# Optimization experiments

Hardware: AMD Instinct MI355X
Metric: run time of the kernel (lower is better)

Reference implementation:

```python
"""Hybrid decoder trunk: DEPTH layers, each with parallel head groups (Hymba-style).

Every layer:
  h   = RMSNorm(x)
  P   = h @ W_in                      one combined projection, columns split into
                                      [q | k | v | gate_B | gate_C | conv_in]
  A   = differential attention (8 heads, QK-norm, shared T5 relative bias)
  Cv  = gate_B * causal_depthwise_conv3(gate_C * conv_in)   (short gated conv)
  x   = x + concat([A, Cv]) @ W_out   one shared output projection
  x   = x + (relu(RMSNorm(x) @ W_up) ** 2) @ W_down         squared-ReLU MLP

Inputs:  x (BATCH, SEQ, D_MODEL) float32 plus per-layer stacked weights.
Output:  (BATCH, SEQ, D_MODEL).
"""
import math
import jax, jax.numpy as jnp
from jax import lax

D_MODEL = 2048
BATCH = 4
SEQ = 2048
DEPTH = 4

ATTN_WIDTH = D_MODEL // 2
CONV_WIDTH = D_MODEL - ATTN_WIDTH
N_HEADS = 8
HEAD_DV = ATTN_WIDTH // N_HEADS
HEAD_DK = HEAD_DV // 2
CONV_K = 3
D_FF = 4 * D_MODEL
NUM_BUCKETS = 32
MAX_DISTANCE = 128
MAX_EXACT = NUM_BUCKETS // 2
Q_BLOCK = 128
EPS = 1e-6
NEG = -1e30
PROJ_WIDTH = 3 * ATTN_WIDTH + 3 * CONV_WIDTH


def _rmsnorm(x, g):
    x32 = x.astype(jnp.float32)
    y = x32 * lax.rsqrt(jnp.mean(x32 * x32, axis=-1, keepdims=True) + EPS)
    return (y * g.astype(jnp.float32)).astype(x.dtype)


def _relative_bucket(dist):
    n = jnp.maximum(dist, 0)
    is_small = n < MAX_EXACT
    nf = jnp.maximum(n, MAX_EXACT).astype(jnp.float32)
    large = MAX_EXACT + (jnp.log(nf / MAX_EXACT) / math.log(MAX_DISTANCE / MAX_EXACT)
                         * (NUM_BUCKETS - MAX_EXACT)).astype(jnp.int32)
    large = jnp.minimum(large, NUM_BUCKETS - 1)
    return jnp.where(is_small, n, large)


def _diff_attention(q, k, v, lam, rel_bias):
    B, S, H, _, dk = q.shape
    dv = v.shape[-1]
    nblk = S // Q_BLOCK
    k_pos = jnp.arange(S, dtype=jnp.int32)
    scale = dk ** -0.5

    def block(args):
        qb, start = args
        q_pos = start + jnp.arange(Q_BLOCK, dtype=jnp.int32)
        dist = q_pos[:, None] - k_pos[None, :]
        bias = jnp.take(rel_bias, _relative_bucket(dist), axis=0)
        bias = bias.reshape(Q_BLOCK, S, H, 2).transpose(2, 3, 0, 1).astype(jnp.float32)
        s = jnp.einsum('bqhmd,bkhmd->bhmqk', qb, k).astype(jnp.float32) * scale + bias
        s = jnp.where(dist >= 0, s, NEG)
        p = jax.nn.softmax(s, axis=-1)
        p = p[:, :, 0] - lam * p[:, :, 1]
        return jnp.einsum('bhqk,bkhd->bqhd', p.astype(v.dtype), v)

    qb = q.reshape(B, nblk, Q_BLOCK, H, 2, dk).transpose(1, 0, 2, 3, 4, 5)
    starts = jnp.arange(nblk, dtype=jnp.int32) * Q_BLOCK
    out = lax.map(block, (qb, starts))
    return out.transpose(1, 0, 2, 3, 4).reshape(B, S, H, dv)


def _short_conv(u, w):
    S = u.shape[1]
    up = jnp.pad(u, ((0, 0), (CONV_K - 1, 0), (0, 0)))
    return sum(w[i] * up[:, i:i + S] for i in range(CONV_K))


def setup_inputs(seed: int = 0) -> dict:
    key = jax.random.key(seed)
    ks = jax.random.split(key, 16)
    f32 = jnp.float32

    def nrm(k, shape, scale):
        return jax.random.normal(k, shape, f32) * scale

    def gain(k, shape):
        return 1.0 + 0.02 * jax.random.normal(k, shape, f32)

    return {
        "x": nrm(ks[0], (BATCH, SEQ, D_MODEL), 1.0),
        "w_in": nrm(ks[1], (DEPTH, D_MODEL, PROJ_WIDTH), D_MODEL ** -0.5),
        "w_out": nrm(ks[2], (DEPTH, ATTN_WIDTH + CONV_WIDTH, D_MODEL), (ATTN_WIDTH + CONV_WIDTH) ** -0.5),
        "conv_w": nrm(ks[3], (DEPTH, CONV_K, CONV_WIDTH), CONV_K ** -0.5),
        "q_norm_g": gain(ks[4], (DEPTH, HEAD_DK)),
        "k_norm_g": gain(ks[5], (DEPTH, HEAD_DK)),
        "lambda_q1": nrm(ks[6], (DEPTH, HEAD_DK), 0.1),
        "lambda_k1": nrm(ks[7], (DEPTH, HEAD_DK), 0.1),
        "lambda_q2": nrm(ks[8], (DEPTH, HEAD_DK), 0.1),
        "lambda_k2": nrm(ks[9], (DEPTH, HEAD_DK), 0.1),
        "subln_g": gain(ks[10], (DEPTH, HEAD_DV)),
        "attn_norm_g": gain(ks[11], (DEPTH, D_MODEL)),
        "mlp_norm_g": gain(ks[12], (DEPTH, D_MODEL)),
        "w_up": nrm(ks[13], (DEPTH, D_MODEL, D_FF), D_MODEL ** -0.5),
        "w_down": nrm(ks[14], (DEPTH, D_FF, D_MODEL), D_FF ** -0.5),
        "rel_bias": nrm(ks[15], (NUM_BUCKETS, 2 * N_HEADS), 0.5),
    }


def reference(x, w_in, w_out, conv_w, q_norm_g, k_norm_g, lambda_q1, lambda_k1,
              lambda_q2, lambda_k2, subln_g, attn_norm_g, mlp_norm_g, w_up, w_down,
              rel_bias):
    B, S, _ = x.shape
    splits = [ATTN_WIDTH, 2 * ATTN_WIDTH, 3 * ATTN_WIDTH,
              3 * ATTN_WIDTH + CONV_WIDTH, 3 * ATTN_WIDTH + 2 * CONV_WIDTH]
    for l in range(DEPTH):
        h = _rmsnorm(x, attn_norm_g[l])
        proj = h @ w_in[l]
        q, k, v, gate_b, gate_c, conv_in = jnp.split(proj, splits, axis=-1)

        q = _rmsnorm(q.reshape(B, S, N_HEADS, 2, HEAD_DK), q_norm_g[l])
        k = _rmsnorm(k.reshape(B, S, N_HEADS, 2, HEAD_DK), k_norm_g[l])
        v = v.reshape(B, S, N_HEADS, HEAD_DV)
        lam_init = 0.8 - 0.6 * math.exp(-0.3 * l)
        lam = (jnp.exp(jnp.sum(lambda_q1[l].astype(jnp.float32) * lambda_k1[l].astype(jnp.float32)))
               - jnp.exp(jnp.sum(lambda_q2[l].astype(jnp.float32) * lambda_k2[l].astype(jnp.float32)))
               + lam_init)
        attn = _diff_attention(q, k, v, lam, rel_bias)
        attn = (_rmsnorm(attn, subln_g[l]) * (1.0 - lam_init)).reshape(B, S, ATTN_WIDTH)

        conv = gate_b * _short_conv(gate_c * conv_in, conv_w[l])

        x = x + jnp.concatenate([attn, conv.astype(attn.dtype)], axis=-1) @ w_out[l]

        hm = _rmsnorm(x, mlp_norm_g[l]) @ w_up[l]
        x = x + jnp.square(jax.nn.relu(hm)) @ w_down[l]
    return x
```

## Files before the change

### kernel.hip

```cpp
#include <hip/hip_runtime.h>
#include <hip/hip_bf16.h>
#include <hip/hip_cooperative_groups.h>
#include <cstdio>
#include <cstdint>
#include <cmath>
namespace cg = cooperative_groups;
namespace pg8 {
#define PG8_LAS __attribute__((address_space(3)))
typedef unsigned short bf16_t;
typedef short bf16x8 __attribute__((ext_vector_type(8)));
typedef float f32x4 __attribute__((ext_vector_type(4)));
typedef unsigned u32x4 __attribute__((ext_vector_type(4)));
constexpr int BM = 256, BK = 64, HALF = 128, HTB = HALF * BK * 2  , STAGE_BYTES = 8 * HTB, NXCD = 8, WGM = 8;

__host__ __device__ __forceinline__ int lds_byte(int r, int c) { const int st = (r >> 4) * 2 + (c >> 5), rr = r & 15, cc = c & 31, ob = rr * 64 + cc * 2; return st * 1024 + (ob ^ (((ob >> 9) & 1) << 5)); }
__host__ __device__ __forceinline__ void stage_rc(int b, int& R, int& C) { const int st = b / 1024, sb = b % 1024, swz = sb ^ (((sb >> 9) & 1) << 5); R = (st >> 1) * 16 + swz / 64; C = (st & 1) * 32 + (swz % 64) / 2; }
__host__ __device__ __forceinline__ int perm32(int rho) { const int n = rho >> 4, i = rho & 15; return 8 * (i >> 2) + 4 * n + (i & 3); }

struct Unit { int pm, pn; };
struct Gemm { const bf16_t* A; const bf16_t* Bt; int M, N, K; int a_blocked; };

struct StaticOrder {
    int nM, nN, nwg, G, c;
    __host__ __device__ void init(int M, int N, int G_, int c_) { nM = M / BM; nN = N / BM; nwg = nM * nN; G = G_; c = c_; }
    __host__ __device__ bool next(int i, Unit& u) const {
        const long L = (long)i * G + c; if (L >= nwg) return false;
        int wgid = (int)L; { const int q = nwg / NXCD, r = nwg % NXCD, xcd = wgid % NXCD, off = wgid / NXCD; wgid = (xcd < r ? xcd * (q + 1) : r * (q + 1) + (xcd - r) * q) + off; }
        const int nig = WGM * nN, gid = wgid / nig, fm = gid * WGM, gsz = (nM - fm) < WGM ? (nM - fm) : WGM;
        u.pm = fm + ((wgid % nig) % gsz); u.pn = (wgid % nig) / gsz; return true;
    }
    __device__ __forceinline__ void a_ready(const Unit&) const {}
    __device__ __forceinline__ void done(const Unit&) const {}
};

__device__ __forceinline__ unsigned cvt_pk_bf16(float lo, float hi) { unsigned r; asm volatile("v_cvt_pk_bf16_f32 %0, %1, %2" : "=v"(r) : "v"(lo), "v"(hi)); return r; }
typedef float f32x2 __attribute__((ext_vector_type(2)));
constexpr float RMS_EPS = 1e-6f;
constexpr float QC2 = 0.125f * 1.4426950408889634f;
typedef unsigned u32x2e __attribute__((ext_vector_type(2)));
__device__ __forceinline__ float row_rstd(const float* ssq, int row) {
    const f32x4* p = (const f32x4*)(ssq + (size_t)row * 32); f32x4 a = p[0];
#pragma unroll
    for (int i = 1; i < 8; ++i) a = a + p[i];
    return 1.0f / sqrtf(((a[0] + a[1]) + (a[2] + a[3])) * (1.0f / 2048.0f) + RMS_EPS);
}
__device__ __forceinline__ void zero_acc(f32x4 (&acc)[2][2][4][2]) {
#pragma unroll
    for (int a = 0; a < 2; ++a)
#pragma unroll
        for (int b = 0; b < 2; ++b)
#pragma unroll
            for (int m = 0; m < 4; ++m)
#pragma unroll
                for (int n = 0; n < 2; ++n) acc[a][b][m][n] = (f32x4){0.f, 0.f, 0.f, 0.f};
}
__device__ __forceinline__ void rows_rstd(float (&rs)[2][4], const float* ssq, int row0, int fq) {
    f32x4 pa[2][4], pb[2][4];
#pragma unroll
    for (int ai = 0; ai < 2; ++ai)
#pragma unroll
        for (int m = 0; m < 4; ++m) { const f32x4* p = (const f32x4*)(ssq + (size_t)(row0 + ai * HALF + m * 16) * 32 + 8 * fq); pa[ai][m] = p[0]; pb[ai][m] = p[1]; }
#pragma unroll
    for (int ai = 0; ai < 2; ++ai)
#pragma unroll
        for (int m = 0; m < 4; ++m) { const f32x4 a = pa[ai][m] + pb[ai][m]; float t = (a[0] + a[1]) + (a[2] + a[3]);
            t += __shfl_xor(t, 16); t += __shfl_xor(t, 32); rs[ai][m] = 1.0f / sqrtf(t * (1.0f / 2048.0f) + RMS_EPS); }
}
struct RsState { f32x4 ra, rb; int pm; };
struct NoState { int pm; };
struct EpiProj {
    typedef RsState State; static constexpr int KR = 1;
    static constexpr bool PERM = true, AFTER_DRAIN = false;
    bf16_t* O; const float* ssq; const float* qg; const float* kg; int ldc; bf16_t* KH; bf16_t* VH;
    __device__ __forceinline__ void init(f32x4 (&acc)[2][2][4][2], State& st, const Unit& u, int wr, int, int fr, int fq) const { zero_acc(acc);
        if (st.pm != u.pm) { float t[2][4]; rows_rstd(t, ssq, u.pm * BM + wr * 64 + fr, fq); st.ra = (f32x4){t[0][0], t[0][1], t[0][2], t[0][3]}; st.rb = (f32x4){t[1][0], t[1][1], t[1][2], t[1][3]}; st.pm = u.pm; } }
    __device__ __forceinline__ void operator()(const f32x4 (&acc)[2][2][4][2], const State& st, const Unit& u, int wr, int wc, int fr, int fq) const {
        const int row0 = u.pm * BM + wr * 64 + fr, col0 = u.pn * BM + wc * 64 + 8 * fq;
        const float rsv[2][4] = {{st.ra[0], st.ra[1], st.ra[2], st.ra[3]}, {st.rb[0], st.rb[1], st.rb[2], st.rb[3]}};
        const bool qk = u.pn < 8, isq = u.pn < 4;
        f32x4 g[2][2];
#pragma unroll
        for (int bj = 0; bj < 2; ++bj)
#pragma unroll
            for (int n = 0; n < 2; ++n) { g[bj][n] = (f32x4){1.f, 1.f, 1.f, 1.f};
                if (qk) { g[bj][n] = *(const f32x4*)((isq ? qg : kg) + 32 * bj + 8 * fq + 4 * n); if (isq) g[bj][n] = g[bj][n] * QC2; } }
#pragma unroll
        for (int ai = 0; ai < 2; ++ai)
#pragma unroll
            for (int m = 0; m < 4; ++m) { const int row = row0 + ai * HALF + m * 16;
                const float rs = rsv[ai][m];
                f32x4 v[2][2];
#pragma unroll
                for (int bj = 0; bj < 2; ++bj)
#pragma unroll
                    for (int n = 0; n < 2; ++n) v[bj][n] = acc[ai][bj][m][n] * rs;
                if (qk) { float s = 0.f;
#pragma unroll
                    for (int bj = 0; bj < 2; ++bj)
#pragma unroll
                        for (int n = 0; n < 2; ++n) { const f32x4 x = v[bj][n]; s += (x[0] * x[0] + x[1] * x[1]) + (x[2] * x[2] + x[3] * x[3]); }
                    s += __shfl_xor(s, 16); s += __shfl_xor(s, 32);
                    const float r = 1.0f / sqrtf(s * (1.0f / 64.0f) + RMS_EPS);
#pragma unroll
                    for (int bj = 0; bj < 2; ++bj)
#pragma unroll
                        for (int n = 0; n < 2; ++n) v[bj][n] = v[bj][n] * r * g[bj][n]; }
                if (u.pn >= 16) {
                    const f32x4 q0 = v[0][0] * v[1][0], q1 = v[0][1] * v[1][1];
                    u32x4 w; w.x = cvt_pk_bf16(q0[0], q0[1]); w.y = cvt_pk_bf16(q0[2], q0[3]); w.z = cvt_pk_bf16(q1[0], q1[1]); w.w = cvt_pk_bf16(q1[2], q1[3]);
                    *(u32x4*)(O + (size_t)row * ldc + 4096 + (u.pn - 16) * 128 + wc * 32 + 8 * fq) = w;
                } else {
                bf16_t* rowp = O + (size_t)row * ldc + col0;
                if (u.pn >= 4 && u.pn < 12) { const int c = (u.pn & 3) * 256 + wc * 64 + 8 * fq; rowp = (u.pn < 8 ? KH : VH) + ((size_t)((row >> 11) * 8 + (c >> 7)) * 2048 + (row & 2047)) * 128 + (c & 127); }
#pragma unroll
                for (int bj = 0; bj < 2; ++bj) { u32x4 w; w.x = cvt_pk_bf16(v[bj][0][0], v[bj][0][1]); w.y = cvt_pk_bf16(v[bj][0][2], v[bj][0][3]); w.z = cvt_pk_bf16(v[bj][1][0], v[bj][1][1]); w.w = cvt_pk_bf16(v[bj][1][2], v[bj][1][3]);
                    *(u32x4*)(rowp + 32 * bj) = w; } } }
    }
};
struct EpiUp {
    typedef RsState State; static constexpr int KR = 1;
    static constexpr bool PERM = true, AFTER_DRAIN = false;
    bf16_t* O; const float* ssq; int ldc;
    __device__ __forceinline__ void init(f32x4 (&acc)[2][2][4][2], State& st, const Unit& u, int wr, int, int fr, int fq) const { zero_acc(acc);
        if (st.pm != u.pm) { float t[2][4]; rows_rstd(t, ssq, u.pm * BM + wr * 64 + fr, fq); st.ra = (f32x4){t[0][0], t[0][1], t[0][2], t[0][3]}; st.rb = (f32x4){t[1][0], t[1][1], t[1][2], t[1][3]}; st.pm = u.pm; } }
    __device__ __forceinline__ void operator()(const f32x4 (&acc)[2][2][4][2], const State& st, const Unit& u, int wr, int wc, int fr, int fq) const {
        const int row0 = u.pm * BM + wr * 64 + fr, col0 = u.pn * BM + wc * 32 + 8 * fq;
        const float rsv[2][4] = {{st.ra[0], st.ra[1], st.ra[2], st.ra[3]}, {st.rb[0], st.rb[1], st.rb[2], st.rb[3]}};
#pragma unroll
        for (int ai = 0; ai < 2; ++ai)
#pragma unroll
            for (int m = 0; m < 4; ++m) { const int row = row0 + ai * HALF + m * 16;
                const float rs = rsv[ai][m];
                bf16_t* rowp = O + ((size_t)(row >> 8) * (ldc >> 6) * 256 + (row & 255)) * 64;
#pragma unroll
                for (int bj = 0; bj < 2; ++bj) { f32x4 v0 = acc[ai][bj][m][0] * rs, v1 = acc[ai][bj][m][1] * rs;
#pragma unroll
                    for (int e = 0; e < 4; ++e) { const float a = fmaxf(v0[e], 0.f), b = fmaxf(v1[e], 0.f); v0[e] = a * a; v1[e] = b * b; }
                    u32x4 w; w.x = cvt_pk_bf16(v0[0], v0[1]); w.y = cvt_pk_bf16(v0[2], v0[3]); w.z = cvt_pk_bf16(v1[0], v1[1]); w.w = cvt_pk_bf16(v1[2], v1[3]);
                    { const int col = col0 + bj * HALF; *(u32x4*)(rowp + (size_t)(col >> 6) * (256 * 64) + (col & 63)) = w; } } }
    }
};
struct EpiResid {
    typedef NoState State; static constexpr int KR = 1;
    static constexpr bool PERM = true, AFTER_DRAIN = false;
    const float* xin_f; float* xout_f; bf16_t* xb; float* ssq; int ldc;
    __device__ __forceinline__ size_t xb_off(int row, int col) const { return ((size_t)(row >> 8) * (ldc >> 6) + (col >> 6)) * (256 * 64) + (size_t)(row & 255) * 64 + (col & 63); }
    __device__ __forceinline__ void init(f32x4 (&acc)[2][2][4][2], State&, const Unit& u, int wr, int wc, int fr, int fq) const {
        const int row0 = u.pm * BM + wr * 64 + fr, col0 = u.pn * BM + wc * 32 + 8 * fq;
        if (xin_f) {
#pragma unroll
            for (int ai = 0; ai < 2; ++ai)
#pragma unroll
                for (int m = 0; m < 4; ++m) { const size_t off = (size_t)(row0 + ai * HALF + m * 16) * ldc + col0;
#pragma unroll
                    for (int bj = 0; bj < 2; ++bj)
#pragma unroll
                        for (int n = 0; n < 2; ++n) acc[ai][bj][m][n] = *(const f32x4*)(xin_f + off + bj * HALF + n * 4); }
        } else {
#pragma unroll
            for (int ai = 0; ai < 2; ++ai)
#pragma unroll
                for (int m = 0; m < 4; ++m) { const size_t off = (size_t)(row0 + ai * HALF + m * 16) * ldc + col0;
#pragma unroll
                    for (int bj = 0; bj < 2; ++bj) { const u32x4 w = *(const u32x4*)(xb + xb_off(row0 + ai * HALF + m * 16, col0 + bj * HALF));
                        acc[ai][bj][m][0] = (f32x4){__uint_as_float(w.x << 16), __uint_as_float(w.x & 0xffff0000u), __uint_as_float(w.y << 16), __uint_as_float(w.y & 0xffff0000u)};
                        acc[ai][bj][m][1] = (f32x4){__uint_as_float(w.z << 16), __uint_as_float(w.z & 0xffff0000u), __uint_as_float(w.w << 16), __uint_as_float(w.w & 0xffff0000u)}; } }
        }
    }
    __device__ __forceinline__ void operator()(const f32x4 (&acc)[2][2][4][2], const State&, const Unit& u, int wr, int wc, int fr, int fq) const {
        const int row0 = u.pm * BM + wr * 64 + fr, col0 = u.pn * BM + wc * 32 + 8 * fq;
        if (xout_f) {
#pragma unroll
            for (int ai = 0; ai < 2; ++ai)
#pragma unroll
                for (int m = 0; m < 4; ++m) { const size_t off = (size_t)(row0 + ai * HALF + m * 16) * ldc + col0;
#pragma unroll
                    for (int bj = 0; bj < 2; ++bj)
#pragma unroll
                        for (int n = 0; n < 2; ++n) *(f32x4*)(xout_f + off + bj * HALF + n * 4) = acc[ai][bj][m][n]; }
        } else {
#pragma unroll
            for (int ai = 0; ai < 2; ++ai)
#pragma unroll
                for (int m = 0; m < 4; ++m) { const int row = row0 + ai * HALF + m * 16; const size_t off = (size_t)row * ldc + col0; float ss = 0.f;
#pragma unroll
                    for (int bj = 0; bj < 2; ++bj) { const f32x4 v0 = acc[ai][bj][m][0], v1 = acc[ai][bj][m][1];
                        u32x4 w; w.x = cvt_pk_bf16(v0[0], v0[1]); w.y = cvt_pk_bf16(v0[2], v0[3]); w.z = cvt_pk_bf16(v1[0], v1[1]); w.w = cvt_pk_bf16(v1[2], v1[3]);
                        *(u32x4*)(xb + xb_off(row, col0 + bj * HALF)) = w;
                        ss += ((v0[0] * v0[0] + v0[1] * v0[1]) + (v0[2] * v0[2] + v0[3] * v0[3])) + ((v1[0] * v1[0] + v1[1] * v1[1]) + (v1[2] * v1[2] + v1[3] * v1[3])); }
                    ss += __shfl_xor(ss, 16); ss += __shfl_xor(ss, 32);
                    if (fq == 0) ssq[(size_t)row * 32 + u.pn * 4 + wc] = ss; }
        }
    }
};
#ifndef KREP
#define KREP 1
#endif
template <class Epi, class Sched, bool ALIGN_EPI = false, bool SP2 = false>
__device__ __forceinline__ void gemm_phase(PG8_LAS unsigned char* lds, const Gemm g, const Sched& S, const Epi& E) {
    int tid_ = threadIdx.x; asm volatile("" : "+v"(tid_));
    const int tid = tid_, wid = __builtin_amdgcn_readfirstlane(tid >> 6), lane = tid & 63, wr = wid >> 2, wc = wid & 3, fr = lane & 15, fq = lane >> 4;
    const int K = g.K, nt = K / BK;
    constexpr int KR = (KREP == 2) ? 2 : Epi::KR;
    const int Ka = g.a_blocked ? BK : g.K;
    unsigned voffA[2], voffB[2];
#pragma unroll
    for (int i = 0; i < 2; ++i) { int R, C; stage_rc(tid * 16 + i * 8192, R, C); const int Rb = Epi::PERM ? ((R & ~31) + perm32(R & 31)) : R;
        voffA[i] = (unsigned)(R * Ka + C) * 2u; voffB[i] = (unsigned)(Rb * BK + C) * 2u; }
    const size_t kstep = (size_t)(BK * 2);
    const size_t hstep = (size_t)HALF * K * 2;
    const size_t kstepB = (size_t)(BM * BK * 2), hstepB = (size_t)(HALF * BK * 2);
    const size_t kstepA = g.a_blocked ? (size_t)(BM * BK * 2) : kstep, hstepA = g.a_blocked ? (size_t)(HALF * BK * 2) : hstep;
    const size_t tstep = 2 * hstep;
    const unsigned ldsw = (unsigned)wid * 1024u;
    const int aoff = lds_byte(wr * 64 + fr, fq * 8), boff = lds_byte(wc * 32 + fr, fq * 8);
#define PG8_SA(b, h) (((b) * 2 + (h)) * HTB)
#define PG8_SB(b, h) ((4 + (b) * 2 + (h)) * HTB)
#define PG8_STAGE(bufoff, gbase, voff) do { _Pragma("unroll") for (int _i = 0; _i < 2; ++_i) \
        __builtin_amdgcn_global_load_lds((const unsigned*)((const char*)(gbase) + (voff)[_i]), (PG8_LAS unsigned*)(lds + (bufoff) + ldsw + _i * 8192), 16, 0, 0); } while (0)
#define PG8_LDA(dst, b, h) do { _Pragma("unroll") for (int m = 0; m < 4; ++m) _Pragma("unroll") for (int k = 0; k < 2; ++k) dst[m][k] = *(const PG8_LAS bf16x8*)(lds + PG8_SA(b, h) + aoff + m * 2048 + k * 1024); } while (0)
#define PG8_LDB(dst, b, h) do { _Pragma("unroll") for (int n = 0; n < 2; ++n) _Pragma("unroll") for (int k = 0; k < 2; ++k) dst[n][k] = *(const PG8_LAS bf16x8*)(lds + PG8_SB(b, h) + boff + n * 2048 + k * 1024); } while (0)
#define PG8_MMA(ai, bj, At, Bt) do { __builtin_amdgcn_s_setprio(1); _Pragma("unroll") for (int m = 0; m < 4; ++m) _Pragma("unroll") for (int n = 0; n < 2; ++n) _Pragma("unroll") for (int k = 0; k < 2; ++k) \
        acc[ai][bj][m][n] = __builtin_amdgcn_mfma_f32_16x16x32_bf16(Bt[n][k], At[m][k], acc[ai][bj][m][n], 0, 0, 0); __builtin_amdgcn_s_setprio(0); } while (0)
#define PG8_WAIT_V(n) asm volatile("s_waitcnt vmcnt(" #n ")" ::: "memory")
#define PG8_WAIT_L(n) asm volatile("s_waitcnt lgkmcnt(" #n ")" ::: "memory")
#define PG8_BAR __builtin_amdgcn_s_barrier()
#define PG8_SCHED __builtin_amdgcn_sched_barrier(0)
    Unit cur, nxt; int ui = 0;
    if (!S.next(0, cur)) return;
    f32x4 acc[2][2][4][2];
    typename Epi::State est; est.pm = -1;
    E.init(acc, est, cur, wr, wc, fr, fq);
    bf16x8 At[4][2], B0[2][2], B1[2][2];
    const char* cA = (const char*)g.A + (size_t)cur.pm * tstep; const char* cB = (const char*)g.Bt + (size_t)cur.pn * tstep;
    S.a_ready(cur);
    if constexpr (SP2) {
        PG8_STAGE(PG8_SB(0, 0), cB, voffB); PG8_STAGE(PG8_SB(0, 1), cB + hstepB, voffB); PG8_STAGE(PG8_SA(0, 0), cA, voffA); PG8_STAGE(PG8_SA(0, 1), cA + hstepA, voffA);
        if (wr == 1) PG8_BAR;
        PG8_WAIT_V(2); PG8_BAR;
        PG8_STAGE(PG8_SB(1, 0), cB + kstepB, voffB); PG8_STAGE(PG8_SA(1, 0), cA + kstepA, voffA); PG8_STAGE(PG8_SB(1, 1), cB + hstepB + kstepB, voffB);
        PG8_WAIT_V(6); PG8_BAR;
// ... 163 lines not shown
__device__ __forceinline__ void pv_all(f32x16* o, lds_cptr vp, bf16x8 pa0, bf16x8 pa1, bf16x8 pa2, bf16x8 pa3) {
  VFrag fa, fb;
  v_read<0>(fa, vp); v_read<1>(fb, vp); SBAR();
  pv_slice(o, fa, pa0); SBAR(); v_read<2>(fa, vp); SBAR();
  pv_slice(o, fb, pa1); SBAR(); v_read<3>(fb, vp); SBAR();
  pv_slice(o, fa, pa2); SBAR();
  pv_slice(o, fb, pa3); SBAR();
}
__device__ __forceinline__ void conv_item(const bf16* __restrict__ P, bf16* __restrict__ MIX, const float* __restrict__ cw, int it, int lane) {
  const unsigned short* Pu = reinterpret_cast<const unsigned short*>(P); unsigned short* Mu = reinterpret_cast<unsigned short*>(MIX);
  const int t0 = it * 4; const bool first = (t0 % SEQ) == 0;
#pragma unroll
  for (int j = 0; j < 2; ++j) { const int c0 = j * 512 + lane * 8;
    float w0[8], w1[8], w2[8];
#pragma unroll
    for (int e = 0; e < 8; ++e) { w0[e] = cw[c0 + e]; w1[e] = cw[1024 + c0 + e]; w2[e] = cw[2048 + c0 + e]; }
    float p[6][8];
#pragma unroll
    for (int k = 0; k < 6; ++k) { const int t = t0 - 2 + k;
      if (k < 2 && first) {
#pragma unroll
        for (int e = 0; e < 8; ++e) p[k][e] = 0.f;
      } else { const u32x4 gp = *(const u32x4*)(Pu + (size_t)t * PW + 4096 + c0);
#pragma unroll
        for (int e = 0; e < 4; ++e) { p[k][2 * e] = __uint_as_float(gp[e] << 16); p[k][2 * e + 1] = __uint_as_float(gp[e] & 0xffff0000u); } } }
#pragma unroll
    for (int i = 0; i < 4; ++i) { const u32x4 gb = *(const u32x4*)(Pu + (size_t)(t0 + i) * PW + 3072 + c0); float r[8];
#pragma unroll
      for (int e = 0; e < 4; ++e) { r[2 * e] = __uint_as_float(gb[e] << 16) * (w0[2 * e] * p[i][2 * e] + w1[2 * e] * p[i + 1][2 * e] + w2[2 * e] * p[i + 2][2 * e]);
        r[2 * e + 1] = __uint_as_float(gb[e] & 0xffff0000u) * (w0[2 * e + 1] * p[i][2 * e + 1] + w1[2 * e + 1] * p[i + 1][2 * e + 1] + w2[2 * e + 1] * p[i + 2][2 * e + 1]); }
      u32x4 o; o.x = cvtpk(r[0], r[1]); o.y = cvtpk(r[2], r[3]); o.z = cvtpk(r[4], r[5]); o.w = cvtpk(r[6], r[7]);
      *(u32x4*)(Mu + (size_t)(t0 + i) * DMODEL + 1024 + c0) = o; } }
}
template <bool FIXED> __device__ __forceinline__ void attn_unit(int b, int h, int qb, const bf16* __restrict__ P, const bf16* __restrict__ KHp, const bf16* __restrict__ VHp, bf16* __restrict__ MIX, const float* __restrict__ BT, const float* __restrict__ subg,
                                          float lam, float post, float sref, const float* __restrict__ cw, int conv_base, char* lds) {
  int tid_ = threadIdx.x; asm volatile("" : "+v"(tid_));
  const int tid = tid_, lane = tid & 63, r32 = lane & 31, hi = lane >> 5;
  const int wid = __builtin_amdgcn_readfirstlane(tid >> 6), m = wid >> 2, wq = wid & 3;
  const long rowbase = (long)b * SEQ; const int q0 = qb * QB, qw0 = q0 + wq * 32;
  float* ws = (float*)(lds + LDS_WS) + wid * 64; float* li_l = ws; float* al_l = ws + 32;
  float* btl = (float*)(lds + LDS_BT);
  for (int i = tid; i < 768; i += 512) btl[i] = BT[(size_t)h * 768 + i] - (FIXED ? sref : 0.f);
  const float* bt = btl + m * 384 + 128;
  const float c31 = BT[(size_t)h * 768 + m * 384 + 128 + 127] - (FIXED ? sref : 0.f);
  f32x16 cfar, czero = f32x16{};
#pragma unroll
  for (int r = 0; r < 16; ++r) cfar[r] = FIXED ? c31 : 0.f;
  float m_reg = -1e30f, l_reg = 0.f; f32x16 o[4] = {}; bf16x8 qr[4];
  const bf16* Qw = P + (rowbase + qw0 + r32) * PW + h * 128 + m * 64 + hi * 8;
#pragma unroll
  for (int d0 = 0; d0 < 4; ++d0) qr[d0] = *reinterpret_cast<const bf16x8*>(Qw + d0 * 16);
  const bf16* Kh = KHp + (size_t)(b * 8 + h) * SEQ * 128; const bf16* Vh = VHp + (size_t)(b * 8 + h) * SEQ * 128;
  unsigned ksrc[2], vsrc[2];
#pragma unroll
  for (int i = 0; i < 2; ++i) { const int pk = wid * 2 + i;
    { const int row = 4 * pk + (lane >> 4), cc = lane & 15; ksrc[i] = (unsigned)(row * 128 + ((cc ^ (row & 7)) * 8)); }
    { const int ob = pk * 1024 + lane * 16, sub = ob >> 9, kk = (sub >> 2) * 8 + ((ob & 511) >> 6), k = (kk & ~0xC) | ((kk & 4) << 1) | ((kk & 8) >> 1), c = (sub & 3) * 32 + ((ob & 63) >> 1);
      vsrc[i] = (unsigned)(k * 128 + c); } }
  typedef __attribute__((address_space(3))) unsigned lds_u32;
  typedef __attribute__((address_space(3))) unsigned char lds_u8;
  lds_u8* const ring = (lds_u8*)lds + wid * 2048;
#define DMA_TILE(t, slot) do { const bf16* kg_ = Kh + (long)(t) * KVBLK * 128; const bf16* vg_ = Vh + (long)(t) * KVBLK * 128; \
    _Pragma("unroll") for (int i_ = 0; i_ < 2; ++i_) { \
      __builtin_amdgcn_global_load_lds((const unsigned*)(kg_ + ksrc[i_]), (lds_u32*)(ring + (slot) * SLOTB + i_ * 1024), 16, 0, 0); \
      __builtin_amdgcn_global_load_lds((const unsigned*)(vg_ + vsrc[i_]), (lds_u32*)(ring + (slot) * SLOTB + SHM_K + i_ * 1024), 16, 0, 0); } } while (0)
#define WAIT_BAR(N) asm volatile("s_waitcnt vmcnt(" #N ") lgkmcnt(0)\n\ts_barrier" ::: "memory")
  const lds_cptr vp0 = (lds_cptr)lds + SHM_K + v_rd_base(lane);
#define RESC(a) do { if (__any((a) < 1.f)) { if (hi == 0) al_l[r32] = (a); asm volatile("s_waitcnt lgkmcnt(0)" ::: "memory"); \
    _Pragma("unroll") for (int d = 0; d < 4; ++d) _Pragma("unroll") for (int r = 0; r < 16; ++r) o[d][r] *= al_l[crow(r, hi)]; } } while (0)
#define SCORE(P0, P1, Kbuf, t, CADD) do { const int dmin_ = qw0 - 64 * (t) - 63; const bool far_ = dmin_ >= 113; CADD = (far_ && !FIXED) ? c31 : 0.f; \
    if (FIXED && far_) { qkt(P0, P1, Kbuf, qr, r32, hi, m, cfar); } \
    else { qkt(P0, P1, Kbuf, qr, r32, hi, m, czero); if (!far_) bias_mask(P0, P1, bt, qw0 + r32 - 64 * (t) - 4 * hi); } } while (0)
  f32x16 p0, p1; float al, ca; bf16x8 pa0, pa1, pa2, pa3; const int NT = 2 * qb + 2;
#ifndef ATT_REP
#define ATT_REP 1
#endif
  const int NTT = ATT_REP * NT;
  DMA_TILE(0, 0); DMA_TILE(1, 1);
  WAIT_BAR(4);
  int slot = 0;
  for (int tt = 0; tt < NTT; ++tt) {
    const int t = (ATT_REP == 1) ? tt : (tt % NT), t2 = (ATT_REP == 1) ? tt + 2 : ((tt + 2) % NT);
    const int s2 = (slot >= 1) ? slot - 1 : 2;
    if (tt + 2 < NTT) DMA_TILE(t2, s2);
    SBAR();
#ifndef ATT_CREP
#define ATT_CREP 1
#endif
#pragma unroll 1
    for (int crep = 0; crep < ATT_CREP; ++crep) {
    SCORE(p0, p1, lds + slot * SLOTB, t, ca);
    if constexpr (FIXED) {
#pragma unroll
      for (int r = 0; r < 16; ++r) p0[r] = __builtin_amdgcn_exp2f(p0[r]);
      finishSM(p0, p1, 1.f, l_reg, pa0, pa1, pa2, pa3); SBAR();
// ... 52 lines not shown
#endif
#ifndef NO_ATTU
#define NO_ATTU 0
#endif
#ifndef NO_P0
#define NO_P0 0
#endif
#ifndef NO_PROJ
#define NO_PROJ 0
#endif
#ifndef NO_ATT
#define NO_ATT 0
#endif
#ifndef NO_OUT
#define NO_OUT 0
#endif
#ifndef NO_UP
#define NO_UP 0
#endif
#ifndef NO_DN
#define NO_DN 0
#endif
#ifndef MK_PER_PHASE
#define MK_PER_PHASE 0
#endif
constexpr int NWAVES = 8;
constexpr int BATCH = 4, SEQ = 2048, T = BATCH * SEQ, D = 2048, PW = 6144, FF = 8192, NH = 8, DEPTH = 4, CONVW = 1024;
constexpr int N_PHASES = 1 + 5 * DEPTH;
constexpr size_t MiB = 1u << 20;
constexpr size_t WS_SSQ = 674 * MiB;
constexpr size_t WS_CTL = 0, CTL_ZERO_BYTES = 64 * 1024;
constexpr size_t WS_BT = 512 * 1024;
constexpr size_t WS_WIN = 2 * MiB, WS_WOUT = 98 * MiB, WS_WUP = 130 * MiB, WS_WDN = 258 * MiB;
constexpr size_t WS_XB = 386 * MiB, WS_PROJ = 418 * MiB, WS_MIX = 514 * MiB, WS_U = 546 * MiB, WS_KH = 684 * MiB, WS_VH = 700 * MiB, WS_END = 716 * MiB;
constexpr int LDS_BYTES = 147456, LDS_BARST = LDS_BYTES - 64;
#define LAS __attribute__((address_space(3)))
#define XB_TMO      128
#define XB_XCNT(j)  (256  + 64 * (j))
#define XB_XSUB(j)  (1280 + 64 * (j))
#define XB_XGEN(j)  (2304 + 64 * (j))
#define XB_TOP      3328
#define XB_TOPGEN   3392
#define XCD_BAR_WORDS 3456
#define XB_SPIN_CAP (1u << 18)

__device__ __forceinline__ unsigned xb_ld(unsigned* p)              { return __hip_atomic_load(p, __ATOMIC_RELAXED, __HIP_MEMORY_SCOPE_AGENT); }
__device__ __forceinline__ unsigned xb_add(unsigned* p, unsigned v) { return __hip_atomic_fetch_add(p, v, __ATOMIC_RELAXED, __HIP_MEMORY_SCOPE_AGENT); }
__device__ __forceinline__ unsigned xb_xcc_id() { return (unsigned)__builtin_amdgcn_s_getreg((3 << 11) | 20) & 0xFu; }
#define XB_SPIN(cond, bar) do { unsigned _sp = 0; while (cond) { __builtin_amdgcn_s_sleep(1); \
    if ((++_sp & 255u) == 0u) { if (xb_ld(&(bar)[XB_TMO])) break; if (_sp > XB_SPIN_CAP) { atomicAdd(&(bar)[XB_TMO], 1u); break; } } } } while (0)

struct XcdBarrier {
    unsigned* bar; unsigned x;
    volatile LAS unsigned* st;
};

__device__ __forceinline__ XcdBarrier xcd_barrier_post(unsigned* bar, volatile LAS unsigned* st) {
    XcdBarrier b; b.bar = bar; b.x = xb_xcc_id(); b.st = st;
    if (threadIdx.x == 0) (void)xb_add(&bar[XB_XCNT(b.x)], 1u);
    return b;
}
__device__ __forceinline__ void xcd_barrier_complete(unsigned* bar, unsigned x, unsigned& nloc, unsigned& nx) {
    const unsigned G = gridDim.x * gridDim.y * gridDim.z;
    unsigned sum, cnt, mine, sp = 0u;
    for (;;) {
        sum = 0u; cnt = 0u; mine = 0u;
#pragma unroll
// ... 26 lines not shown
            xb_add(&bar[XB_XGEN(b.x)], 1u);
            asm volatile("s_waitcnt vmcnt(0)" ::: "memory");
        } else {
            XB_SPIN(xb_ld(&bar[XB_XGEN(b.x)]) == gen, bar);
            __builtin_amdgcn_fence(__ATOMIC_ACQUIRE, "agent");
            asm volatile("s_waitcnt vmcnt(0)" ::: "memory");
        }
    }
    __syncthreads();
}

typedef unsigned short bf16;
typedef unsigned v4u __attribute__((ext_vector_type(4)));
typedef float f32x4 __attribute__((ext_vector_type(4)));
__device__ __forceinline__ unsigned f2bf(float f) { unsigned u = __builtin_bit_cast(unsigned, f); return (u + 0x7fffu + ((u >> 16) & 1u)) >> 16; }
__device__ __forceinline__ unsigned pk2(float lo, float hi) { return f2bf(lo) | (f2bf(hi) << 16); }
__device__ __forceinline__ float wave_sum(float v) {
#pragma unroll
    for (int o = 1; o < 64; o <<= 1) v += __shfl_xor(v, o);
    return v;
}
__device__ __forceinline__ int win_row(int n) {
    if (n >= 4096) { const int isci = n >= 5120 ? 1 : 0, ch = n - (isci ? 5120 : 4096); return (16 + (ch >> 7)) * 256 + isci * 128 + (ch & 127); }
    const int c = n & 255; return (n & ~255) + ((c >> 5) & 1) * 128 + (c >> 6) * 32 + (c & 31); }
struct TItem { const float* src; const float* g; bf16* dst; int N, K, perm; };
__device__ __forceinline__ void titem_load(const TItem& d, f32x4 (&v)[16], float (&gg)[16], int lane) {
#pragma unroll
    for (int i = 0; i < 16; ++i) { const int kk = 32 * (i >> 3) + 8 * (lane >> 4) + (i & 7); v[i] = *(const f32x4*)(d.src + (size_t)kk * d.N + (lane & 15) * 4); gg[i] = d.g ? d.g[kk] : 1.f; }
}
__device__ __forceinline__ void titem_process(const TItem& d, const f32x4 (&v)[16], const float (&gg)[16], int lane) {
    const int n0 = d.perm >> 1;
#pragma unroll
    for (int j = 0; j < 4; ++j) { const int n = n0 + 4 * (lane & 15) + j, nr = (d.perm & 1) ? win_row(n) : n;
        bf16* rowp = d.dst + ((size_t)(nr >> 8) * (d.K >> 6) * 256 + (nr & 255)) * 64 + 8 * (lane >> 4);
#pragma unroll
        for (int h = 0; h < 2; ++h) { v4u o;
            o.x = pg8::cvt_pk_bf16(v[8 * h + 0][j] * gg[8 * h + 0], v[8 * h + 1][j] * gg[8 * h + 1]); o.y = pg8::cvt_pk_bf16(v[8 * h + 2][j] * gg[8 * h + 2], v[8 * h + 3][j] * gg[8 * h + 3]);
            o.z = pg8::cvt_pk_bf16(v[8 * h + 4][j] * gg[8 * h + 4], v[8 * h + 5][j] * gg[8 * h + 5]); o.w = pg8::cvt_pk_bf16(v[8 * h + 6][j] * gg[8 * h + 6], v[8 * h + 7][j] * gg[8 * h + 7]);
            *(v4u*)(rowp + 32 * h) = o; } }
}
__device__ __forceinline__ int t5_bucket(int d) {
    if (d < 16) return d;
    const int th[15] = {19, 21, 24, 27, 31, 35, 40, 46, 52, 59, 67, 77, 87, 99, 113};
    int b = 16;
#pragma unroll
    for (int i = 0; i < 15; ++i) b += (d >= th[i]) ? 1 : 0;
    return b;
}
struct Args { const float* in[18]; int ph_lo, ph_hi; };

__global__ void __launch_bounds__(NWAVES * 64, 2) hybrid_fwd(Args args) {
    extern __shared__ __attribute__((aligned(16))) unsigned char lds[];
    cg::grid_group grid = cg::this_grid();
    const int tid = threadIdx.x, lane = tid & 63, wave = __builtin_amdgcn_readfirstlane(tid >> 6);
    const int G = gridDim.x, bx = blockIdx.x;
    const int vcu = (G % 8 == 0) ? (bx % 8) * (G / 8) + bx / 8 : bx;
    const int lo = args.ph_lo, hi = args.ph_hi;
    if (tid < 16) ((volatile LAS unsigned*)((LAS unsigned char*)lds + LDS_BARST))[tid] = 0u;
    __syncthreads();
    const XcdBarrier xbar = xcd_barrier_post((unsigned*)args.in[17], (volatile LAS unsigned*)((LAS unsigned char*)lds + LDS_BARST));
#define IN(k) (lo <= (k) && (k) < hi)
#ifdef NO_SYNC
#define SEAM(k) do { } while (0)
#else
#define SEAM(k) do { if ((k) + 1 < hi) { if ((k) == 0) grid.sync(); else xcd_barrier(xbar); if (DUP & 16) { xcd_barrier(xbar); xcd_barrier(xbar); } } } while (0)
#endif

    for (int rep = 0; rep < ((DUP & 1) ? 2 : 1); ++rep)
    if (IN(0) && !NO_P0) {
        int z = 0; asm volatile("" : "+s"(z));
        unsigned char* ws = (unsigned char*)args.in[z + 17]; float* ssq = (float*)(ws + WS_SSQ); float* BT = (float*)(ws + WS_BT); bf16* XB = (bf16*)(ws + WS_XB);
        const int gw = vcu * NWAVES + wave, NGW = G * NWAVES;
        constexpr int I_IN = (D / 64) * (PW / 64), I_OUT = (D / 64) * (D / 64), I_UP = (D / 64) * (FF / 64), I_DN = (FF / 64) * (D / 64), I_L = I_IN + I_OUT + I_UP + I_DN;
        const float* const w_in = args.in[z + 1]; const float* const w_out = args.in[z + 2]; const float* const w_up = args.in[z + 13]; const float* const w_dn = args.in[z + 14];
        const float* const g_attn = args.in[z + 11]; const float* const g_mlp = args.in[z + 12];
        auto decode = [&](int it) -> TItem {
            const int l = it / I_L; int r = it % I_L; TItem d;
            const float* W; bf16* WT; const float* g = nullptr; int K = D, N = D, perm = 0;
            if (r < I_IN) { W = w_in + (size_t)l * D * PW; WT = (bf16*)(ws + WS_WIN) + (size_t)l * PW * D; N = PW; g = g_attn + l * D; perm = 1; }
            else if ((r -= I_IN) < I_OUT) { W = w_out + (size_t)l * D * D; WT = (bf16*)(ws + WS_WOUT) + (size_t)l * D * D; }
            else if ((r -= I_OUT) < I_UP) { W = w_up + (size_t)l * D * FF; WT = (bf16*)(ws + WS_WUP) + (size_t)l * FF * D; N = FF; g = g_mlp + l * D; }
            else { r -= I_UP; W = w_dn + (size_t)l * FF * D; WT = (bf16*)(ws + WS_WDN) + (size_t)l * D * FF; K = FF; }
            const int nblk = N / 64, k0 = 64 * (r / nblk), n0 = 64 * (r % nblk);
            d.src = W + (size_t)k0 * N + n0; d.g = g ? g + k0 : nullptr; d.dst = WT + (size_t)(k0 >> 6) * (256 * 64); d.N = N; d.K = K; d.perm = perm | (n0 << 1);
            return d; };
        {
            int it = gw; f32x4 va[16]; float ga[16]; TItem d0;
            if (it < DEPTH * I_L) { d0 = decode(it); titem_load(d0, va, ga, lane); }
            while (it < DEPTH * I_L) {
                const int itn = it + NGW; f32x4 vb[16]; float gb[16]; TItem d1;
                if (itn < DEPTH * I_L) { d1 = decode(itn); titem_load(d1, vb, gb, lane); }
                titem_process(d0, va, ga, lane);
                if (itn < DEPTH * I_L) {
#pragma unroll
                    for (int i = 0; i < 16; ++i) { va[i] = vb[i]; ga[i] = gb[i]; }
                    d0 = d1; }
                it = itn;
            }
        }
        const int gt = bx * (NWAVES * 64) + tid, NGT = G * NWAVES * 64;
        for (int i = gt; i < 16 * 384; i += NGT) { const int hm = i / 384, d = i % 384 - 128;
            BT[i] = d < 0 ? -1e30f : args.in[z + 15][t5_bucket(d > 127 ? 127 : d) * 16 + hm] * 1.4426950408889634f; }
        const float* x = args.in[z + 0];
        for (int row = gw; row < T; row += NGW) {
            const f32x4* xr = (const f32x4*)(x + (size_t)row * D) + lane; float s = 0.f;
            bf16* const xbrow = XB + (size_t)(row >> 8) * (D / 64) * (256 * 64) + (size_t)(row & 255) * 64;
#pragma unroll
            for (int j = 0; j < 8; ++j) { const f32x4 v = xr[64 * j]; s += (v[0] * v[0] + v[1] * v[1]) + (v[2] * v[2] + v[3] * v[3]);
                { const int col = 256 * j + 4 * lane; *(unsigned long long*)(xbrow + (size_t)(col >> 6) * (256 * 64) + (col & 63)) = (unsigned long long)pk2(v[0], v[1]) | ((unsigned long long)pk2(v[2], v[3]) << 32); } }
            s = wave_sum(s); if (lane < 32) ssq[(size_t)row * 32 + lane] = (lane == 0) ? s : 0.f;
        }
        SEAM(0);
    }

    for (int l = 0; l < DEPTH; ++l) {
        const int p0 = 1 + 5 * l;
        for (int rep = 0; rep < ((DUP & 2) ? 2 : 1); ++rep)
        if (IN(p0) && !NO_PROJ) {
            int ll = l, z = 0; asm volatile("" : "+s"(ll), "+s"(z));
            unsigned char* w = (unsigned char*)args.in[z + 17]; float* xout = (float*)args.in[z + 16];
            pg8::Gemm g{(const bf16*)(w + WS_XB), (const bf16*)(w + WS_WIN) + (size_t)ll * PW * D, T, PW, D, 1  }; pg8::StaticOrder S; S.init(T, PW, G, bx);
            pg8::EpiProj E{(bf16*)(w + WS_PROJ), (const float*)(w + WS_SSQ) + (size_t)(2 * ll) * T * 32, args.in[z + 4] + ll * 64, args.in[z + 5] + ll * 64, PW, (bf16*)(w + WS_KH), (bf16*)(w + WS_VH)};
            pg8::gemm_phase<pg8::EpiProj, pg8::StaticOrder, true, true>((LAS unsigned char*)lds, g, S, E);
            SEAM(p0);
        }
        for (int rep = 0; rep < ((DUP & 4) ? 2 : 1); ++rep)
        if (IN(p0 + 1) && !NO_ATT) {
            int ll = l, z = 0; asm volatile("" : "+s"(ll), "+s"(z));
            unsigned char* w = (unsigned char*)args.in[z + 17]; float* xout = (float*)args.in[z + 16];
            const bf16* PROJ = (const bf16*)(w + WS_PROJ); bf16* MIX = (bf16*)(w + WS_MIX); const float* BT = (const float*)(w + WS_BT);
            const float lam_init = 0.8f - 0.6f * expf(-0.3f * (float)ll);
            float a = args.in[z + 6][ll * 64 + lane] * args.in[z + 7][ll * 64 + lane], b2 = args.in[z + 8][ll * 64 + lane] * args.in[z + 9][ll * 64 + lane];
            a = wave_sum(a); b2 = wave_sum(b2);
            const float lam = expf(a) - expf(b2) + lam_init;
            float gqm = fabsf(args.in[z + 4][ll * 64 + lane]), gkm = fabsf(args.in[z + 5][ll * 64 + lane]);
#pragma unroll
            for (int o = 1; o < 64; o <<= 1) { gqm = fmaxf(gqm, __shfl_xor(gqm, o)); gkm = fmaxf(gkm, __shfl_xor(gkm, o)); }
            const float gqk = gqm * gkm;
            for (int pr = vcu; pr < BATCH * NH * 8 && !NO_ATTU; pr += G) {
                const int bh = pr >> 3, s = pr & 7;
#pragma unroll 1
                for (int half = 0; half < 2; ++half)
                {   const int qb = half == 0 ? 15 - s : s, hh = bh % NH;
                    float bm = fmaxf(fmaxf(BT[hh * 768 + 128 + lane], BT[hh * 768 + 128 + 64 + lane]), fmaxf(BT[hh * 768 + 384 + 128 + lane], BT[hh * 768 + 384 + 128 + 64 + lane]));
#pragma unroll
                    for (int o = 1; o < 64; o <<= 1) bm = fmaxf(bm, __shfl_xor(bm, o));
                    const float sref = 11.8f * gqk + bm + 0.25f;
                    if (sref <= 40.f) att::attn_unit<true>(bh / NH, hh, qb, (const att::bf16*)PROJ, (const att::bf16*)(w + WS_KH), (const att::bf16*)(w + WS_VH), (att::bf16*)MIX, BT, args.in[z + 10] + ll * 128, lam, 1.0f - lam_init, sref, args.in[z + 3] + (size_t)ll * 3 * CONVW, pr * 8 + half * 4, (char*)lds);
                    else att::attn_unit<false>(bh / NH, hh, qb, (const att::bf16*)PROJ, (const att::bf16*)(w + WS_KH), (const att::bf16*)(w + WS_VH), (att::bf16*)MIX, BT, args.in[z + 10] + ll * 128, lam, 1.0f - lam_init, 0.f, args.in[z + 3] + (size_t)ll * 3 * CONVW, pr * 8 + half * 4, (char*)lds);
                }
            }
            SEAM(p0 + 1);
        }
        if (IN(p0 + 2) && !NO_OUT) {
            int ll = l, z = 0; asm volatile("" : "+s"(ll), "+s"(z));
            unsigned char* w = (unsigned char*)args.in[z + 17]; float* xout = (float*)args.in[z + 16];
            pg8::Gemm g{(const bf16*)(w + WS_MIX), (const bf16*)(w + WS_WOUT) + (size_t)ll * D * D, T, D, D, 0}; pg8::StaticOrder S; S.init(T, D, G, bx);
            pg8::EpiResid E{(ll == 0) ? args.in[z + 0] : (const float*)nullptr, (float*)nullptr, (bf16*)(w + WS_XB), (float*)(w + WS_SSQ) + (size_t)(2 * ll + 1) * T * 32, D};
            pg8::gemm_phase<pg8::EpiResid, pg8::StaticOrder, false, true>((LAS unsigned char*)lds, g, S, E);
            SEAM(p0 + 2);
        }
        for (int rep = 0; rep < ((DUP & 8) ? 2 : 1); ++rep)
        if (IN(p0 + 3) && !NO_UP) {
            int ll = l, z = 0; asm volatile("" : "+s"(ll), "+s"(z));
            unsigned char* w = (unsigned char*)args.in[z + 17]; float* xout = (float*)args.in[z + 16];
            pg8::Gemm g{(const bf16*)(w + WS_XB), (const bf16*)(w + WS_WUP) + (size_t)ll * FF * D, T, FF, D, 1  }; pg8::StaticOrder S; S.init(T, FF, G, bx);
            pg8::EpiUp E{(bf16*)(w + WS_U), (const float*)(w + WS_SSQ) + (size_t)(2 * ll + 1) * T * 32, FF};
            pg8::gemm_phase<pg8::EpiUp, pg8::StaticOrder, true, true>((LAS unsigned char*)lds, g, S, E);
            SEAM(p0 + 3);
        }
        if (IN(p0 + 4) && !NO_DN) {
            int ll = l, z = 0; asm volatile("" : "+s"(ll), "+s"(z));
            unsigned char* w = (unsigned char*)args.in[z + 17]; float* xout = (float*)args.in[z + 16];
            pg8::Gemm g{(const bf16*)(w + WS_U), (const bf16*)(w + WS_WDN) + (size_t)ll * D * FF, T, D, FF, 1  }; pg8::StaticOrder S; S.init(T, D, G, bx);
            pg8::EpiResid E{(const float*)nullptr, (ll == DEPTH - 1) ? xout : (float*)nullptr, (bf16*)(w + WS_XB), (float*)(w + WS_SSQ) + (size_t)(2 * ll + 2) * T * 32, D};
            pg8::gemm_phase<pg8::EpiResid, pg8::StaticOrder, false, true>((LAS unsigned char*)lds, g, S, E);
            SEAM(p0 + 4);
        }
    }
#undef IN
#undef SEAM
}
// ... 30 lines not shown
```

Before: 3.383 ms.

## Use sub-tiled blocked layout for GEMM operands and read K/V from projection buffer

Introduces a blk_off layout that stores 256x64 operand blocks as 16x32 sub-tiles matching the LDS staging pattern. The layout is applied to activations (XB, U), weights and the GEMM load offsets, so each global load covers a contiguous chunk. It also drops the separate per-head K/V scatter buffers: attention now DMA-loads K and V straight from the strided projection rows, which removes those extra writes but makes the attention loads strided across PW. Everything that writes or reads these buffers has to agree on the new layout.

```diff
diff --git a/kernel.hip b/kernel.hip
--- a/kernel.hip
+++ b/kernel.hip
@@ -17,6 +17,7 @@
 __host__ __device__ __forceinline__ void stage_rc(int b, int& R, int& C) { const int st = b / 1024, sb = b % 1024, swz = sb ^ (((sb >> 9) & 1) << 5); R = (st >> 1) * 16 + swz / 64; C = (st & 1) * 32 + (swz % 64) / 2; }
 __host__ __device__ __forceinline__ int perm32(int rho) { const int n = rho >> 4, i = rho & 15; return 8 * (i >> 2) + 4 * n + (i & 3); }
 
+__host__ __device__ __forceinline__ int blk_off(int r, int c) { const int rr = r & 127; return (r >> 7) * 8192 + (((rr >> 4) * 2 + (c >> 5)) * 512) + (rr & 15) * 32 + (c & 31); }
 struct Unit { int pm, pn; };
 struct Gemm { const bf16_t* A; const bf16_t* Bt; int M, N, K; int a_blocked; };
 
@@ -71,7 +72,7 @@
 struct EpiProj {
     typedef RsState State; static constexpr int KR = 1;
     static constexpr bool PERM = true, AFTER_DRAIN = false;
-    bf16_t* O; const float* ssq; const float* qg; const float* kg; int ldc; bf16_t* KH; bf16_t* VH;
+    bf16_t* O; const float* ssq; const float* qg; const float* kg; int ldc;
     __device__ __forceinline__ void init(f32x4 (&acc)[2][2][4][2], State& st, const Unit& u, int wr, int, int fr, int fq) const { zero_acc(acc);
         if (st.pm != u.pm) { float t[2][4]; rows_rstd(t, ssq, u.pm * BM + wr * 64 + fr, fq); st.ra = (f32x4){t[0][0], t[0][1], t[0][2], t[0][3]}; st.rb = (f32x4){t[1][0], t[1][1], t[1][2], t[1][3]}; st.pm = u.pm; } }
     __device__ __forceinline__ void operator()(const f32x4 (&acc)[2][2][4][2], const State& st, const Unit& u, int wr, int wc, int fr, int fq) const {
@@ -111,7 +112,6 @@
                     *(u32x4*)(O + (size_t)row * ldc + 4096 + (u.pn - 16) * 128 + wc * 32 + 8 * fq) = w;
                 } else {
                 bf16_t* rowp = O + (size_t)row * ldc + col0;
-                if (u.pn >= 4 && u.pn < 12) { const int c = (u.pn & 3) * 256 + wc * 64 + 8 * fq; rowp = (u.pn < 8 ? KH : VH) + ((size_t)((row >> 11) * 8 + (c >> 7)) * 2048 + (row & 2047)) * 128 + (c & 127); }
 #pragma unroll
                 for (int bj = 0; bj < 2; ++bj) { u32x4 w; w.x = cvt_pk_bf16(v[bj][0][0], v[bj][0][1]); w.y = cvt_pk_bf16(v[bj][0][2], v[bj][0][3]); w.z = cvt_pk_bf16(v[bj][1][0], v[bj][1][1]); w.w = cvt_pk_bf16(v[bj][1][2], v[bj][1][3]);
                     *(u32x4*)(rowp + 32 * bj) = w; } } }
@@ -131,20 +131,20 @@
 #pragma unroll
             for (int m = 0; m < 4; ++m) { const int row = row0 + ai * HALF + m * 16;
                 const float rs = rsv[ai][m];
-                bf16_t* rowp = O + ((size_t)(row >> 8) * (ldc >> 6) * 256 + (row & 255)) * 64;
+                bf16_t* rowp = O + (size_t)(row >> 8) * (ldc >> 6) * (256 * 64);
 #pragma unroll
                 for (int bj = 0; bj < 2; ++bj) { f32x4 v0 = acc[ai][bj][m][0] * rs, v1 = acc[ai][bj][m][1] * rs;
 #pragma unroll
                     for (int e = 0; e < 4; ++e) { const float a = fmaxf(v0[e], 0.f), b = fmaxf(v1[e], 0.f); v0[e] = a * a; v1[e] = b * b; }
                     u32x4 w; w.x = cvt_pk_bf16(v0[0], v0[1]); w.y = cvt_pk_bf16(v0[2], v0[3]); w.z = cvt_pk_bf16(v1[0], v1[1]); w.w = cvt_pk_bf16(v1[2], v1[3]);
-                    { const int col = col0 + bj * HALF; *(u32x4*)(rowp + (size_t)(col >> 6) * (256 * 64) + (col & 63)) = w; } } }
+                    { const int col = col0 + bj * HALF; *(u32x4*)(rowp + (size_t)(col >> 6) * (256 * 64) + blk_off(row & 255, col & 63)) = w; } } }
     }
 };
 struct EpiResid {
     typedef NoState State; static constexpr int KR = 1;
     static constexpr bool PERM = true, AFTER_DRAIN = false;
     const float* xin_f; float* xout_f; bf16_t* xb; float* ssq; int ldc;
-    __device__ __forceinline__ size_t xb_off(int row, int col) const { return ((size_t)(row >> 8) * (ldc >> 6) + (col >> 6)) * (256 * 64) + (size_t)(row & 255) * 64 + (col & 63); }
+    __device__ __forceinline__ size_t xb_off(int row, int col) const { return ((size_t)(row >> 8) * (ldc >> 6) + (col >> 6)) * (256 * 64) + blk_off(row & 255, col & 63); }
     __device__ __forceinline__ void init(f32x4 (&acc)[2][2][4][2], State&, const Unit& u, int wr, int wc, int fr, int fq) const {
         const int row0 = u.pm * BM + wr * 64 + fr, col0 = u.pn * BM + wc * 32 + 8 * fq;
         if (xin_f) {
@@ -206,7 +206,7 @@
     unsigned voffA[2], voffB[2];
 #pragma unroll
     for (int i = 0; i < 2; ++i) { int R, C; stage_rc(tid * 16 + i * 8192, R, C); const int Rb = Epi::PERM ? ((R & ~31) + perm32(R & 31)) : R;
-        voffA[i] = (unsigned)(R * Ka + C) * 2u; voffB[i] = (unsigned)(Rb * BK + C) * 2u; }
+        voffA[i] = g.a_blocked ? (unsigned)blk_off(R, C) * 2u : (unsigned)(R * Ka + C) * 2u; voffB[i] = (unsigned)blk_off(Rb, C) * 2u; }
     const size_t kstep = (size_t)(BK * 2);
     const size_t hstep = (size_t)HALF * K * 2;
     const size_t kstepB = (size_t)(BM * BK * 2), hstepB = (size_t)(HALF * BK * 2);
@@ -436,7 +436,7 @@
       u32x4 o; o.x = cvtpk(r[0], r[1]); o.y = cvtpk(r[2], r[3]); o.z = cvtpk(r[4], r[5]); o.w = cvtpk(r[6], r[7]);
       *(u32x4*)(Mu + (size_t)(t0 + i) * DMODEL + 1024 + c0) = o; } }
 }
-template <bool FIXED> __device__ __forceinline__ void attn_unit(int b, int h, int qb, const bf16* __restrict__ P, const bf16* __restrict__ KHp, const bf16* __restrict__ VHp, bf16* __restrict__ MIX, const float* __restrict__ BT, const float* __restrict__ subg,
+template <bool FIXED> __device__ __forceinline__ void attn_unit(int b, int h, int qb, const bf16* __restrict__ P, bf16* __restrict__ MIX, const float* __restrict__ BT, const float* __restrict__ subg,
                                           float lam, float post, float sref, const float* __restrict__ cw, int conv_base, char* lds) {
   int tid_ = threadIdx.x; asm volatile("" : "+v"(tid_));
   const int tid = tid_, lane = tid & 63, r32 = lane & 31, hi = lane >> 5;
@@ -454,17 +454,17 @@
   const bf16* Qw = P + (rowbase + qw0 + r32) * PW + h * 128 + m * 64 + hi * 8;
 #pragma unroll
   for (int d0 = 0; d0 < 4; ++d0) qr[d0] = *reinterpret_cast<const bf16x8*>(Qw + d0 * 16);
-  const bf16* Kh = KHp + (size_t)(b * 8 + h) * SEQ * 128; const bf16* Vh = VHp + (size_t)(b * 8 + h) * SEQ * 128;
+  const bf16* Kh = P + rowbase * PW + 1024 + h * 128; const bf16* Vh = P + rowbase * PW + 2048 + h * 128;
   unsigned ksrc[2], vsrc[2];
 #pragma unroll
   for (int i = 0; i < 2; ++i) { const int pk = wid * 2 + i;
-    { const int row = 4 * pk + (lane >> 4), cc = lane & 15; ksrc[i] = (unsigned)(row * 128 + ((cc ^ (row & 7)) * 8)); }
+    { const int row = 4 * pk + (lane >> 4), cc = lane & 15; ksrc[i] = (unsigned)(row * PW + ((cc ^ (row & 7)) * 8)); }
     { const int ob = pk * 1024 + lane * 16, sub = ob >> 9, kk = (sub >> 2) * 8 + ((ob & 511) >> 6), k = (kk & ~0xC) | ((kk & 4) << 1) | ((kk & 8) >> 1), c = (sub & 3) * 32 + ((ob & 63) >> 1);
-      vsrc[i] = (unsigned)(k * 128 + c); } }
+      vsrc[i] = (unsigned)(k * PW + c); } }
   typedef __attribute__((address_space(3))) unsigned lds_u32;
   typedef __attribute__((address_space(3))) unsigned char lds_u8;
   lds_u8* const ring = (lds_u8*)lds + wid * 2048;
-#define DMA_TILE(t, slot) do { const bf16* kg_ = Kh + (long)(t) * KVBLK * 128; const bf16* vg_ = Vh + (long)(t) * KVBLK * 128; \
+#define DMA_TILE(t, slot) do { const bf16* kg_ = Kh + (long)(t) * KVBLK * PW; const bf16* vg_ = Vh + (long)(t) * KVBLK * PW; \
     _Pragma("unroll") for (int i_ = 0; i_ < 2; ++i_) { \
       __builtin_amdgcn_global_load_lds((const unsigned*)(kg_ + ksrc[i_]), (lds_u32*)(ring + (slot) * SLOTB + i_ * 1024), 16, 0, 0); \
       __builtin_amdgcn_global_load_lds((const unsigned*)(vg_ + vsrc[i_]), (lds_u32*)(ring + (slot) * SLOTB + SHM_K + i_ * 1024), 16, 0, 0); } } while (0)
@@ -583,7 +583,7 @@
 constexpr size_t WS_CTL = 0, CTL_ZERO_BYTES = 64 * 1024;
 constexpr size_t WS_BT = 512 * 1024;
 constexpr size_t WS_WIN = 2 * MiB, WS_WOUT = 98 * MiB, WS_WUP = 130 * MiB, WS_WDN = 258 * MiB;
-constexpr size_t WS_XB = 386 * MiB, WS_PROJ = 418 * MiB, WS_MIX = 514 * MiB, WS_U = 546 * MiB, WS_KH = 684 * MiB, WS_VH = 700 * MiB, WS_END = 716 * MiB;
+constexpr size_t WS_XB = 386 * MiB, WS_PROJ = 418 * MiB, WS_MIX = 514 * MiB, WS_U = 546 * MiB, WS_END = 684 * MiB;
 constexpr int LDS_BYTES = 147456, LDS_BARST = LDS_BYTES - 64;
 #define LAS __attribute__((address_space(3)))
 #define XB_TMO      128
@@ -676,12 +676,12 @@
     const int n0 = d.perm >> 1;
 #pragma unroll
     for (int j = 0; j < 4; ++j) { const int n = n0 + 4 * (lane & 15) + j, nr = (d.perm & 1) ? win_row(n) : n;
-        bf16* rowp = d.dst + ((size_t)(nr >> 8) * (d.K >> 6) * 256 + (nr & 255)) * 64 + 8 * (lane >> 4);
+        bf16* rowp = d.dst + (size_t)(nr >> 8) * (d.K >> 6) * (256 * 64);
 #pragma unroll
         for (int h = 0; h < 2; ++h) { v4u o;
             o.x = pg8::cvt_pk_bf16(v[8 * h + 0][j] * gg[8 * h + 0], v[8 * h + 1][j] * gg[8 * h + 1]); o.y = pg8::cvt_pk_bf16(v[8 * h + 2][j] * gg[8 * h + 2], v[8 * h + 3][j] * gg[8 * h + 3]);
             o.z = pg8::cvt_pk_bf16(v[8 * h + 4][j] * gg[8 * h + 4], v[8 * h + 5][j] * gg[8 * h + 5]); o.w = pg8::cvt_pk_bf16(v[8 * h + 6][j] * gg[8 * h + 6], v[8 * h + 7][j] * gg[8 * h + 7]);
-            *(v4u*)(rowp + 32 * h) = o; } }
+            *(v4u*)(rowp + pg8::blk_off(nr & 255, 8 * (lane >> 4) + 32 * h)) = o; } }
 }
 __device__ __forceinline__ int t5_bucket(int d) {
     if (d < 16) return d;
@@ -748,10 +748,10 @@
         const float* x = args.in[z + 0];
         for (int row = gw; row < T; row += NGW) {
             const f32x4* xr = (const f32x4*)(x + (size_t)row * D) + lane; float s = 0.f;
-            bf16* const xbrow = XB + (size_t)(row >> 8) * (D / 64) * (256 * 64) + (size_t)(row & 255) * 64;
+            bf16* const xbrow = XB + (size_t)(row >> 8) * (D / 64) * (256 * 64);
 #pragma unroll
             for (int j = 0; j < 8; ++j) { const f32x4 v = xr[64 * j]; s += (v[0] * v[0] + v[1] * v[1]) + (v[2] * v[2] + v[3] * v[3]);
-                { const int col = 256 * j + 4 * lane; *(unsigned long long*)(xbrow + (size_t)(col >> 6) * (256 * 64) + (col & 63)) = (unsigned long long)pk2(v[0], v[1]) | ((unsigned long long)pk2(v[2], v[3]) << 32); } }
+                { const int col = 256 * j + 4 * lane; *(unsigned long long*)(xbrow + (size_t)(col >> 6) * (256 * 64) + pg8::blk_off(row & 255, col & 63)) = (unsigned long long)pk2(v[0], v[1]) | ((unsigned long long)pk2(v[2], v[3]) << 32); } }
             s = wave_sum(s); if (lane < 32) ssq[(size_t)row * 32 + lane] = (lane == 0) ? s : 0.f;
         }
         SEAM(0);
@@ -764,7 +764,7 @@
             int ll = l, z = 0; asm volatile("" : "+s"(ll), "+s"(z));
             unsigned char* w = (unsigned char*)args.in[z + 17]; float* xout = (float*)args.in[z + 16];
             pg8::Gemm g{(const bf16*)(w + WS_XB), (const bf16*)(w + WS_WIN) + (size_t)ll * PW * D, T, PW, D, 1  }; pg8::StaticOrder S; S.init(T, PW, G, bx);
-            pg8::EpiProj E{(bf16*)(w + WS_PROJ), (const float*)(w + WS_SSQ) + (size_t)(2 * ll) * T * 32, args.in[z + 4] + ll * 64, args.in[z + 5] + ll * 64, PW, (bf16*)(w + WS_KH), (bf16*)(w + WS_VH)};
+            pg8::EpiProj E{(bf16*)(w + WS_PROJ), (const float*)(w + WS_SSQ) + (size_t)(2 * ll) * T * 32, args.in[z + 4] + ll * 64, args.in[z + 5] + ll * 64, PW};
             pg8::gemm_phase<pg8::EpiProj, pg8::StaticOrder, true, true>((LAS unsigned char*)lds, g, S, E);
             SEAM(p0);
         }
@@ -790,8 +790,8 @@
 #pragma unroll
                     for (int o = 1; o < 64; o <<= 1) bm = fmaxf(bm, __shfl_xor(bm, o));
                     const float sref = 11.8f * gqk + bm + 0.25f;
-                    if (sref <= 40.f) att::attn_unit<true>(bh / NH, hh, qb, (const att::bf16*)PROJ, (const att::bf16*)(w + WS_KH), (const att::bf16*)(w + WS_VH), (att::bf16*)MIX, BT, args.in[z + 10] + ll * 128, lam, 1.0f - lam_init, sref, args.in[z + 3] + (size_t)ll * 3 * CONVW, pr * 8 + half * 4, (char*)lds);
-                    else att::attn_unit<false>(bh / NH, hh, qb, (const att::bf16*)PROJ, (const att::bf16*)(w + WS_KH), (const att::bf16*)(w + WS_VH), (att::bf16*)MIX, BT, args.in[z + 10] + ll * 128, lam, 1.0f - lam_init, 0.f, args.in[z + 3] + (size_t)ll * 3 * CONVW, pr * 8 + half * 4, (char*)lds);
+                    if (sref <= 40.f) att::attn_unit<true>(bh / NH, hh, qb, (const att::bf16*)PROJ, (att::bf16*)MIX, BT, args.in[z + 10] + ll * 128, lam, 1.0f - lam_init, sref, args.in[z + 3] + (size_t)ll * 3 * CONVW, pr * 8 + half * 4, (char*)lds);
+                    else att::attn_unit<false>(bh / NH, hh, qb, (const att::bf16*)PROJ, (att::bf16*)MIX, BT, args.in[z + 10] + ll * 128, lam, 1.0f - lam_init, 0.f, args.in[z + 3] + (size_t)ll * 3 * CONVW, pr * 8 + half * 4, (char*)lds);
                 }
             }
             SEAM(p0 + 1);
```

Result: faster. 3.315 ms (-2.0%).
